# Optimization experiments

Measured on AMD Instinct MI355X. Metric: run time of the kernel, lower is better.

Reference implementation:

```python
import math
import jax
import jax.numpy as jnp
from jax import lax

D_MODEL = 2048
BATCH = 1
SEQ = 8192
DEPTH = 2

CTX_LEN = 256
GRID_W = 64
N_MIXERS = 2
N_RWKV = (DEPTH + N_MIXERS - 1) // N_MIXERS
N_HYENA = DEPTH // N_MIXERS
RWKV_HEAD = 64
RWKV_HEADS = D_MODEL // RWKV_HEAD
DECAY_LORA = 96
ICLR_LORA = 96
GATE_LORA = 256
GN_EPS = 64e-5
L2_EPS = 1e-12
HYENA_EMB = 33
HYENA_WIDTH = 64
HYENA_TARGET = 1e-2
HYENA_PCT_SHORT = 0.3
HYENA_PCT_LONG = 1.5
HYENA_MAX_DECAY = math.log(HYENA_TARGET) / HYENA_PCT_SHORT
HYENA_MIN_DECAY = math.log(HYENA_TARGET) / HYENA_PCT_LONG
FFN_HIDDEN = int(math.ceil(8 * D_MODEL / 3 / 256)) * 256
RMS_EPS = 1e-6
F32 = jnp.float32


def rms_norm(x, g):
    x32 = x.astype(F32)
    y = x32 * lax.rsqrt(jnp.mean(x32 * x32, axis=-1, keepdims=True) + RMS_EPS)
    return y.astype(x.dtype) * g


def modulate(h, shift, scale):
    return h * (1 + scale) + shift


def swiglu(h, w1, w3, w2):
    return (jax.nn.silu(h @ w1) * (h @ w3)) @ w2


def seq_shift(h):
    half = h.shape[-1] // 2
    prev = jnp.pad(h[:, :-1, :half], ((0, 0), (1, 0), (0, 0)))
    nxt = jnp.pad(h[:, 1:, half:], ((0, 0), (0, 1), (0, 0)))
    return jnp.concatenate([prev, nxt], axis=-1)


def grid_shift(h):
    B, L, D = h.shape
    rows = L // GRID_W
    g = h.reshape(B, rows, GRID_W, D)
    q = D // 4
    left = jnp.pad(g[:, :, :-1, :q], ((0, 0), (0, 0), (1, 0), (0, 0)))
    right = jnp.pad(g[:, :, 1:, q:2 * q], ((0, 0), (0, 0), (0, 1), (0, 0)))
    up = jnp.pad(g[:, :-1, :, 2 * q:3 * q], ((0, 0), (1, 0), (0, 0), (0, 0)))
    down = jnp.pad(g[:, 1:, :, 3 * q:], ((0, 0), (0, 1), (0, 0), (0, 0)))
    return jnp.concatenate([left, right, up, down], axis=-1).reshape(B, L, D)


def rwkv7_inputs(h, hs, p):
    B, L, D = h.shape
    H, N = RWKV_HEADS, RWKV_HEAD
    xx = hs - h
    xr, xw, xk, xv, xa, xg = [h + xx * p["mu"][m] for m in range(6)]
    r = (xr @ p["w_r"]).reshape(B, L, H, N).astype(F32)
    k = (xk @ p["w_k"]).reshape(B, L, H, N).astype(F32)
    v = (xv @ p["w_v"]).reshape(B, L, H, N).astype(F32)
    kk = k * p["k_k"].reshape(H, N)
    kk = kk / jnp.maximum(jnp.linalg.norm(kk, axis=-1, keepdims=True), L2_EPS)
    dirs = []
    for d in range(2):
        w_log = -jax.nn.softplus(-(p["w0"][d] + jnp.tanh(xw @ p["w1"][d]) @ p["w2"][d]).astype(F32)) - 0.5
        decay = jnp.exp(-jnp.exp(w_log)).reshape(B, L, H, N)
        a = jax.nn.sigmoid((p["a0"][d] + (xa @ p["a1"][d]) @ p["a2"][d]).astype(F32)).reshape(B, L, H, N)
        k_d = k * (1 + (a - 1) * p["k_a"].reshape(H, N))
        dirs.append((decay, k_d, kk * a))
    return {"r": r, "v": v, "kk": kk, "xg": xg, "dirs": dirs}


def wkv7_scan(r, decay, k, v, kk, b, s0, reverse):
    def step(s, inp):
        r_t, w_t, k_t, v_t, kk_t, b_t = inp
        sa = jnp.einsum("bhvk,bhk->bhv", s, -kk_t)
        s = s * w_t[:, :, None, :] + sa[..., None] * b_t[:, :, None, :] + v_t[..., None] * k_t[:, :, None, :]
        return s, jnp.einsum("bhvk,bhk->bhv", s, r_t)
    xs = tuple(jnp.moveaxis(t, 1, 0) for t in (r, decay, k, v, kk, b))
    s_fin, ys = lax.scan(step, s0, xs, reverse=reverse)
    return jnp.moveaxis(ys, 0, 1), s_fin


def rwkv7_readout(y, q, p, dtype):
    B, L, H, N = y.shape
    mean = jnp.mean(y, axis=-1, keepdims=True)
    var = jnp.mean(jnp.square(y - mean), axis=-1, keepdims=True)
    yn = ((y - mean) * lax.rsqrt(var + GN_EPS)).reshape(B, L, H * N) * p["lnx_w"] + p["lnx_b"]
    k_both = q["dirs"][0][1] + q["dirs"][1][1]
    bonus = jnp.sum(q["r"] * k_both * p["r_k"], axis=-1, keepdims=True) * q["v"]
    g = jax.nn.sigmoid(q["xg"] @ p["g1"]) @ p["g2"]
    return ((yn + bonus.reshape(B, L, H * N)) * g).astype(dtype) @ p["w_o"]


def rwkv7_mixer(hc, hl, p, ctx_out):
    B = hl.shape[0]
    qc = rwkv7_inputs(hc, seq_shift(hc), p)
    ql = rwkv7_inputs(hl, grid_shift(hl), p)
    s_zero = jnp.zeros((B, RWKV_HEADS, RWKV_HEAD, RWKV_HEAD), F32)
    yc_sum = 0.0
    yl_sum = 0.0
    for d, reverse in enumerate((False, True)):
        decay_c, k_c, b_c = qc["dirs"][d]
        yc, s_c = wkv7_scan(qc["r"], decay_c, k_c, qc["v"], qc["kk"], b_c, s_zero, reverse)
        decay_l, k_l, b_l = ql["dirs"][d]
        yl, _ = wkv7_scan(ql["r"], decay_l, k_l, ql["v"], ql["kk"], b_l, s_c, reverse)
        yc_sum = yc_sum + yc
        yl_sum = yl_sum + yl
    out_l = rwkv7_readout(yl_sum, ql, p, hl.dtype)
    out_c = rwkv7_readout(yc_sum, qc, p, hc.dtype) if ctx_out else None
    return out_l, out_c


def centred_conv3(u, w, b):
    up = jnp.pad(u, ((0, 0), (1, 1), (0, 0)))
    return up[:, :-2] * w[0] + up[:, 1:-1] * w[1] + up[:, 2:] * w[2] + b


def hyena_filter(L, p):
    t = jnp.linspace(0.0, 1.0, L, dtype=F32)[:, None]
    bands = (HYENA_EMB - 1) // 2
    w = 2 * math.pi * jnp.arange(L, dtype=F32)[:, None] / L
    f = jnp.linspace(1e-4, bands - 1, bands, dtype=F32)[None, :]
    z = jnp.concatenate([t, jnp.cos(f * w), -jnp.sin(f * w)], axis=-1)
    act = lambda u: jnp.sin(p["freq"] * u)
    hid = act(z @ p["f_w0"] + p["f_b0"])
    hid = act(hid @ p["f_w1"] + p["f_b1"])
    hid = act(hid @ p["f_w2"] + p["f_b2"])
    h = (hid @ p["f_wout"]).astype(F32)
    deltas = jnp.abs(jnp.linspace(HYENA_MIN_DECAY, HYENA_MAX_DECAY, D_MODEL, dtype=F32))
    window = jnp.exp(-t * deltas)
    h_fwd = h[:, :D_MODEL] * window
    h_bwd = h[:, D_MODEL:] * window
    return jnp.concatenate([h_fwd, jnp.zeros((1, D_MODEL), F32), h_bwd[:0:-1]], axis=0)


def long_conv(u, filt):
    L = u.shape[1]
    n = 2 * L
    u_f = jnp.fft.rfft(u.astype(F32), n=n, axis=1)
    f_f = jnp.fft.rfft(filt, n=n, axis=0)
    return jnp.fft.irfft(u_f * f_f[None], n=n, axis=1)[:, :L].astype(u.dtype)


def hyena_mixer(h, p):
    L = h.shape[1]
    u = centred_conv3(h @ p["in_w"] + p["in_b"], p["short_w"], p["short_b"])
    x0, x1, v = jnp.split(u, 3, axis=-1)
    v = v * x1
    v = long_conv(v, hyena_filter(L, p)) + v * p["bias"]
    return (v * x0) @ p["out_w"] + p["out_b"]


def setup_inputs(seed: int = 0) -> dict:
    key = jax.random.key(seed)
    ks = iter(jax.random.split(key, 64))
    nrm = lambda shape, std: jax.random.normal(next(ks), shape, F32) * std
    uni = lambda shape, lo, hi: jax.random.uniform(next(ks), shape, F32, lo, hi)
    D, F, H, N = D_MODEL, FFN_HIDDEN, RWKV_HEADS, RWKV_HEAD
    A, Bh, W = N_RWKV, N_HYENA, HYENA_WIDTH
    return {
        "x": nrm((BATCH, SEQ, D), 1.0),
        "c": nrm((BATCH, D), 1.0),
        "ctx": nrm((BATCH, CTX_LEN, D), 1.0),
        "c_ctx": nrm((D,), 1.0),
        "ada_w": nrm((DEPTH, D, 6 * D), D ** -0.5),
        "ada_b": nrm((DEPTH, 6 * D), 0.02),
        "norm1_g": 1.0 + nrm((DEPTH, D), 0.02),
        "norm2_g": 1.0 + nrm((DEPTH, D), 0.02),
        "ffn_w1": nrm((DEPTH, D, F), D ** -0.5),
        "ffn_w3": nrm((DEPTH, D, F), D ** -0.5),
        "ffn_w2": nrm((DEPTH, F, D), F ** -0.5),
        "rw_mu": uni((A, 6, D), 0.0, 1.0),
        "rw_w_r": nrm((A, D, D), D ** -0.5),
        "rw_w_k": nrm((A, D, D), D ** -0.5),
        "rw_w_v": nrm((A, D, D), D ** -0.5),
        "rw_w_o": nrm((A, D, D), D ** -0.5),
        "rw_w0": uni((A, 2, D), -6.0, -1.0),
        "rw_w1": nrm((A, 2, D, DECAY_LORA), D ** -0.5),
        "rw_w2": nrm((A, 2, DECAY_LORA, D), 0.1 * DECAY_LORA ** -0.5),
        "rw_a0": nrm((A, 2, D), 0.1),
        "rw_a1": nrm((A, 2, D, ICLR_LORA), D ** -0.5),
        "rw_a2": nrm((A, 2, ICLR_LORA, D), 0.1 * ICLR_LORA ** -0.5),
        "rw_g1": nrm((A, D, GATE_LORA), D ** -0.5),
        "rw_g2": nrm((A, GATE_LORA, D), GATE_LORA ** -0.5),
        "rw_k_k": 0.85 + nrm((A, D), 0.02),
        "rw_k_a": 1.0 + nrm((A, D), 0.02),
        "rw_r_k": nrm((A, H, N), 0.1),
        "rw_lnx_w": 1.0 + nrm((A, D), 0.02),
        "rw_lnx_b": nrm((A, D), 0.02),
        "hy_in_w": nrm((Bh, D, 3 * D), D ** -0.5),
        "hy_in_b": nrm((Bh, 3 * D), 0.02),
        "hy_short_w": nrm((Bh, 3, 3 * D), 3 ** -0.5),
        "hy_short_b": nrm((Bh, 3 * D), 0.02),
        "hy_f_w0": nrm((Bh, HYENA_EMB, W), HYENA_EMB ** -0.5),
        "hy_f_b0": nrm((Bh, W), 0.1),
        "hy_f_w1": nrm((Bh, W, W), W ** -0.5),
        "hy_f_b1": nrm((Bh, W), 0.1),
        "hy_f_w2": nrm((Bh, W, W), W ** -0.5),
        "hy_f_b2": nrm((Bh, W), 0.1),
        "hy_f_freq": 1.0 + nrm((Bh, W), 0.02),
        "hy_f_wout": nrm((Bh, W, 2 * D), 0.005),
        "hy_bias": nrm((Bh, D), 1.0),
        "hy_out_w": nrm((Bh, D, D), D ** -0.5),
        "hy_out_b": nrm((Bh, D), 0.02),
        "final_g": 1.0 + nrm((D,), 0.02),
    }


def reference(x, c, ctx, c_ctx, ada_w, ada_b, norm1_g, norm2_g, ffn_w1, ffn_w3, ffn_w2,
              rw_mu, rw_w_r, rw_w_k, rw_w_v, rw_w_o, rw_w0, rw_w1, rw_w2, rw_a0, rw_a1, rw_a2,
              rw_g1, rw_g2, rw_k_k, rw_k_a, rw_r_k, rw_lnx_w, rw_lnx_b,
              hy_in_w, hy_in_b, hy_short_w, hy_short_b, hy_f_w0, hy_f_b0, hy_f_w1, hy_f_b1,
              hy_f_w2, hy_f_b2, hy_f_freq, hy_f_wout, hy_bias, hy_out_w, hy_out_b, final_g):
    s_lat = jax.nn.silu(c)
    s_ctx = jax.nn.silu(c_ctx)[None]
    xl, xc = x, ctx
    for i in range(DEPTH):
        is_rwkv = i % N_MIXERS == 0
        j = i // N_MIXERS
        ctx_later = any(k % N_MIXERS == 0 for k in range(i + 1, DEPTH))
        need_ctx = is_rwkv or ctx_later
        sh1, sc1, gt1, sh2, sc2, gt2 = jnp.split((s_lat @ ada_w[i] + ada_b[i])[:, None, :], 6, axis=-1)
        hl = modulate(rms_norm(xl, norm1_g[i]), sh1, sc1)
        if need_ctx:
            csh1, csc1, cgt1, csh2, csc2, cgt2 = jnp.split((s_ctx @ ada_w[i] + ada_b[i])[:, None, :], 6, axis=-1)
            hc = modulate(rms_norm(xc, norm1_g[i]), csh1, csc1)
        if is_rwkv:
            p = {"mu": rw_mu[j], "w_r": rw_w_r[j], "w_k": rw_w_k[j], "w_v": rw_w_v[j], "w_o": rw_w_o[j],
                 "w0": rw_w0[j], "w1": rw_w1[j], "w2": rw_w2[j], "a0": rw_a0[j], "a1": rw_a1[j],
                 "a2": rw_a2[j], "g1": rw_g1[j], "g2": rw_g2[j], "k_k": rw_k_k[j], "k_a": rw_k_a[j],
                 "r_k": rw_r_k[j], "lnx_w": rw_lnx_w[j], "lnx_b": rw_lnx_b[j]}
            yl, yc = rwkv7_mixer(hc, hl, p, ctx_later)
# ... rest of the reference not shown
```

## Files before the change

### kernel.hip

```cpp
#include <hip/hip_runtime.h>
#include <hip/hip_cooperative_groups.h>
#include <cstdio>
#include <cstdint>
namespace cg = cooperative_groups;

#define LAS __attribute__((address_space(3)))
typedef unsigned short bf16_t;
typedef short bf16x8 __attribute__((ext_vector_type(8)));
typedef float f32x4 __attribute__((ext_vector_type(4)));
typedef float f32x2 __attribute__((ext_vector_type(2)));
typedef unsigned u32x4 __attribute__((ext_vector_type(4)));
typedef unsigned u32x2 __attribute__((ext_vector_type(2)));

constexpr int D = 2048, L = 8192, CT = 256, MT = L + CT, FF = 5632, NH = 32, HN = 64;
constexpr int NTHR = 512;
constexpr size_t MiB = 1u << 20;
constexpr size_t WS_MOD = 0;
constexpr size_t WS_RSTD = 256 * 1024;
constexpr size_t WS_TW1 = 320 * 1024;
constexpr size_t WS_TW2 = 384 * 1024;
constexpr size_t WS_TBL = 512 * 1024;
constexpr size_t WS_BAR = 768 * 1024;
constexpr size_t WS_HIDP = 1 * MiB;
constexpr size_t WS_WOUTP = 5 * MiB;
// ... 414 lines not shown
        const unsigned gen = old / nloc;
        if (old + 1u == (gen + 1u) * nloc) {
            __builtin_amdgcn_fence(__ATOMIC_RELEASE, "agent");
            asm volatile("s_waitcnt vmcnt(0)" ::: "memory");
            const unsigned og = xb_add(&bar[XB_TOP], 1u);
            const unsigned tg = og / nx;
            if (og + 1u == (tg + 1u) * nx) xb_add(&bar[XB_TOPGEN], 1u);
            else XB_SPIN(xb_ld(&bar[XB_TOPGEN]) == tg, bar);
            __builtin_amdgcn_fence(__ATOMIC_ACQUIRE, "agent");
            xb_add(&bar[XB_XGEN(b.x)], 1u);
            asm volatile("s_waitcnt vmcnt(0)" ::: "memory");
        } else {
            XB_SPIN(xb_ld(&bar[XB_XGEN(b.x)]) == gen, bar);
            __builtin_amdgcn_fence(__ATOMIC_ACQUIRE, "agent");
            asm volatile("s_waitcnt vmcnt(0)" ::: "memory");
        }
    }
    __syncthreads();
}

__global__ void __launch_bounds__(NTHR, 2) mega(Args a) {
    extern __shared__ __attribute__((aligned(16))) unsigned char lds_raw[];
    cg::grid_group grid = cg::this_grid();
    LAS unsigned char* lds = (LAS unsigned char*)lds_raw;
    LAS float* smf = (LAS float*)lds_raw;
    const int G = gridDim.x, bid = blockIdx.x, NGW = G * 8;
    const size_t GT = (size_t)G * NTHR;
#define PH_VARS const int tid = otid(), lane = tid & 63, wave = __builtin_amdgcn_readfirstlane(tid >> 6); const int gw = bid * 8 + wave; const size_t gtid = (size_t)bid * NTHR + tid; (void)lane; (void)gw; (void)gtid; (void)wave;
#define MOD ((float*)(a.ws + WS_MOD))
#define RSTD ((float*)(a.ws + WS_RSTD))
#define TW1 ((f32x2*)(a.ws + WS_TW1))
#define TW2 ((f32x2*)(a.ws + WS_TW2))
#define HIDP ((bf16_t*)(a.ws + WS_HIDP))
#define WOUTP ((bf16_t*)(a.ws + WS_WOUTP))
#define WCAT ((bf16_t*)(a.ws + WS_WCAT))
#define W2CAT ((bf16_t*)(a.ws + WS_W2CAT))
#define WO ((bf16_t*)(a.ws + WS_WO))
#define WF13_0 ((bf16_t*)(a.ws + WS_WF13_0))
#define WF2_0 ((bf16_t*)(a.ws + WS_WF2_0))
#define XM ((bf16_t*)(a.ws + WS_XM))
#define Y0 ((bf16_t*)(a.ws + WS_Y0))
#define Y1 ((bf16_t*)(a.ws + WS_Y1))
#define AO ((bf16_t*)(a.ws + WS_AO))
#define RB ((bf16_t*)(a.ws + WS_RB))
#define VB ((bf16_t*)(a.ws + WS_VB))
#define KF ((float*)(a.ws + WS_KF))
#define L1B ((bf16_t*)(a.ws + WS_L1))
#define DEC ((float*)(a.ws + WS_DEC))
#define ASB ((bf16_t*)(a.ws + WS_ASB))
#define GB ((bf16_t*)(a.ws + WS_GB))
#define WHYIN ((bf16_t*)(a.ws + WS_WHYIN))
#define WHYOUT ((bf16_t*)(a.ws + WS_WHYOUT))
#define WF13_1 ((bf16_t*)(a.ws + WS_WF13_1))
#define WF2_1 ((bf16_t*)(a.ws + WS_WF2_1))
#define A2 ((bf16_t*)(a.ws + WS_A2))
#define UPRE ((bf16_t*)(a.ws + WS_UPRE))
#define HID ((bf16_t*)(a.ws + WS_HID))
#define ZT ((float*)(a.ws + WS_ZT))
#define FILT ((float*)(a.ws + WS_FILT))
#define VVT ((float*)(a.ws + WS_VVT))
#define X0T ((float*)(a.ws + WS_X0T))
#define XL (a.out)
#define IN(k) ldp_(tbl, k)

    volatile LAS unsigned* xb_st = (volatile LAS unsigned*)(lds_raw + XB_LDS_OFF);
    if (threadIdx.x < 4) xb_st[threadIdx.x] = 0u;
    __syncthreads();
    const XcdBarrier xbar = xcd_barrier_post((unsigned*)(a.ws + WS_BAR), xb_st);
#define GRID_BAR() xcd_barrier(xbar)
    unsigned long long* tbl = (unsigned long long*)(a.ws + WS_TBL) + (size_t)blockIdx.x * 64;
    if (threadIdx.x == 0) {
#pragma unroll
        for (int i = 0; i < 45; ++i) tbl[i] = (unsigned long long)a.in[i];
    }
    __syncthreads();
    for (int rep_ = 0; rep_ < 1 + (int)((REPMASK >> 0) & 1u); ++rep_) { PH_VARS
        const float* cv = IN(1); const float* ccv = IN(3); const float* W = IN(4); const float* Bv = IN(5);
        for (int i = tid; i < D; i += NTHR) { const float v = cv[i]; smf[i] = v / (1.f + expf(-v)); const float w = ccv[i]; smf[D + i] = w / (1.f + expf(-w)); }
        __syncthreads();
        LAS float* red = smf + 2 * D;
        for (int cb = bid; cb < 256; cb += G) {
            const int col0 = cb * 48, c4 = tid % 12, rg = tid / 12;
            if (rg < 42) {
                f32x4 aL0 = (f32x4){0.f, 0.f, 0.f, 0.f}, aC0 = aL0, aL1 = aL0;
                const float* w0p = W + col0 + 4 * c4; const float* w1p = W + (size_t)D * 12288 + col0 + 4 * c4;
#pragma unroll 6
                for (int r = rg; r < D; r += 42) {
                    const f32x4 x0 = *(const f32x4*)(w0p + (size_t)r * 12288), x1 = *(const f32x4*)(w1p + (size_t)r * 12288);
                    const float sl = smf[r], sc = smf[D + r];
                    aL0 += x0 * sl; aC0 += x0 * sc; aL1 += x1 * sl;
                }
#pragma unroll
                for (int j = 0; j < 4; ++j) { red[(0 * 42 + rg) * 48 + 4 * c4 + j] = aL0[j]; red[(1 * 42 + rg) * 48 + 4 * c4 + j] = aC0[j]; red[(2 * 42 + rg) * 48 + 4 * c4 + j] = aL1[j]; }
            }
            __syncthreads();
            if (tid < 144) { const int which = tid / 48, cl = tid % 48; float s = 0.f;
                for (int q = 0; q < 42; ++q) s += red[(which * 42 + q) * 48 + cl];
                s += Bv[(which == 2 ? 12288 : 0) + col0 + cl]; MOD[which * 12288 + col0 + cl] = s; }
            __syncthreads();
        }
    }
    for (int rep_ = 0; rep_ < 1 + (int)((REPMASK >> 0) & 1u); ++rep_) { PH_VARS
        const float* xin_ = IN(0); const float* cin_ = IN(2);
        for (int r = gw; r < MT; r += NGW) { const float* src = r < L ? xin_ + (size_t)r * D : cin_ + (size_t)(r - L) * D; float s = 0.f;
#pragma unroll
            for (int j = 0; j < 8; ++j) { const f32x4 v = *(const f32x4*)(src + 4 * lane + 256 * j); s += v.x * v.x + v.y * v.y + v.z * v.z + v.w * v.w; }
            s = wave_sum(s); if (lane == 0) RSTD[r] = 1.0f / sqrtf(s * (1.f / D) + 1e-6f); }
    }
    for (int rep_ = 0; rep_ < 1 + (int)((REPMASK >> 0) & 1u); ++rep_) { PH_VARS
        for (size_t k = gtid; k < 8192; k += GT) { const float t1 = (float)k * (1.f / 4096.f), t2 = (float)k * (1.f / 8192.f);
            TW1[k] = (f32x2){cospif(t1), -sinpif(t1)}; TW2[k] = (f32x2){cospif(t2), -sinpif(t2)}; }
    }
    if (a.ws == nullptr) grid.sync();
    GRID_BAR();

    for (int rep_ = 0; rep_ < 1 + (int)((REPMASK >> 1) & 1u); ++rep_) { PH_VARS
      if (wave >= 4) {
        const size_t gtid4 = (size_t)bid * 256 + (tid - 256), GT4 = (size_t)G * 256;
        for (size_t i = gtid4; i < (size_t)2 * 64 * D / 8; i += GT4) { const size_t e = i * 8; const int blk = (int)(e / (64 * D)); const size_t off = e % (64 * D);
            *(u32x4*)(WCAT + (size_t)(blk == 0 ? 6336 : 6592) * D + off) = (u32x4){0u, 0u, 0u, 0u}; }
        const float* w2 = IN(18); const float* a2 = IN(21); const float* g2 = IN(23);
#pragma unroll 4
        for (size_t i = gtid4; i < (size_t)10240 * 256; i += GT4) { const int n = (int)(i % 10240), k = (int)(i / 10240); float v = 0.f;
            if (n < 8192) { const int nn = n & 4095, d = nn >> 11, c = nn & 2047, kk = k - 96 * d; const float* src = n < 4096 ? w2 : a2;
                if (kk >= 0 && kk < 96) v = src[((size_t)d * 96 + kk) * D + c]; }
            else v = g2[(size_t)k * D + (n - 8192)];
            W2CAT[(size_t)n * 256 + k] = f2bf(v); }
        LAS float* scr = smf + (wave - 4) * (64 * 33);
        constexpr int I_SQ = 32 * 64, I_L = 32 * 3, I_G1 = 32 * 8, I_F = 32 * 176, I_F2 = 88 * 64;
        constexpr int NIT = 3 * I_SQ + 4 * I_L + I_G1; (void)I_F; (void)I_F2;
        for (int it = bid * 4 + (wave - 4); it < NIT; it += G * 4) {
            int r = it;
            if (r < I_SQ) { transpose_mat(IN(12), D, WCAT, D, 0, 0, r, scr, lane); continue; } r -= I_SQ;
            if (r < I_SQ) { transpose_mat(IN(13), D, WCAT, D, 0, 2048, r, scr, lane); continue; } r -= I_SQ;
            if (r < I_SQ) { transpose_mat(IN(14), D, WCAT, D, 0, 4096, r, scr, lane); continue; } r -= I_SQ;
            if (r < I_L) { transpose_mat(IN(17), 96, WCAT, D, 0, 6144, r, scr, lane); continue; } r -= I_L;
            if (r < I_L) { transpose_mat(IN(17) + (size_t)D * 96, 96, WCAT, D, 0, 6240, r, scr, lane); continue; } r -= I_L;
            if (r < I_L) { transpose_mat(IN(20), 96, WCAT, D, 0, 6400, r, scr, lane); continue; } r -= I_L;
            if (r < I_L) { transpose_mat(IN(20) + (size_t)D * 96, 96, WCAT, D, 0, 6496, r, scr, lane); continue; } r -= I_L;
            transpose_mat(IN(22), 256, WCAT, D, 0, 6656, r, scr, lane);
        }
      } else
      for (int hh = 0; hh < 2; ++hh) {
        const int c0 = tid * 4 + 1024 * hh; const float* g1 = IN(6); const float* mu = IN(11); const float* xin_ = IN(0); const float* cin_ = IN(2);
        const f32x4 gv = *(const f32x4*)(g1 + c0);
        const f32x4 scL = *(const f32x4*)(MOD + 2048 + c0), shL = *(const f32x4*)(MOD + c0);
        const f32x4 scC = *(const f32x4*)(MOD + 12288 + 2048 + c0), shC = *(const f32x4*)(MOD + 12288 + c0);
        const f32x4 AL = gv * (scL + 1.f), AC = gv * (scC + 1.f);
        f32x4 muv[6];
#pragma unroll
        for (int m = 0; m < 6; ++m) muv[m] = *(const f32x4*)(mu + m * D + c0);
        const int q = c0 >> 9;
        for (int t0 = bid; t0 < MT; t0 += 3 * G) {
            f32x4 xv[3], xn[3]; float rs[3], rn[3]; bool vld[3], latv[3]; int tt[3];
#pragma unroll
            for (int j = 0; j < 3; ++j) {
                int t = t0 + j * G; if (t >= MT) t = t0; tt[j] = t;
                const bool lat = t < L; int tn = t; bool valid;
                if (lat) { const int col = t & 63, row = t >> 6;
                    if (q == 0) { valid = col > 0; tn = t - 1; } else if (q == 1) { valid = col < 63; tn = t + 1; } else if (q == 2) { valid = row > 0; tn = t - 64; } else { valid = row < 127; tn = t + 64; } }
                else { const int i = t - L; if (q < 2) { valid = i > 0; tn = t - 1; } else { valid = i < CT - 1; tn = t + 1; } }
                if (!valid) tn = t;
                const float* xp = lat ? xin_ + (size_t)t * D : cin_ + (size_t)(t - L) * D;
                const float* xq = lat ? xin_ + (size_t)tn * D : cin_ + (size_t)(tn - L) * D;
                xv[j] = *(const f32x4*)(xp + c0); xn[j] = *(const f32x4*)(xq + c0); rs[j] = RSTD[t]; rn[j] = RSTD[tn]; vld[j] = valid; latv[j] = lat;
            }
#pragma unroll
            for (int j = 0; j < 3; ++j) {
                if (j > 0 && t0 + j * G >= MT) continue;
                const f32x4 Am = latv[j] ? AL : AC, Sh = latv[j] ? shL : shC;
                const f32x4 h = xv[j] * rs[j] * Am + Sh;
                f32x4 hs = xn[j] * rn[j] * Am + Sh; if (!vld[j]) hs = (f32x4){0.f, 0.f, 0.f, 0.f};
                const f32x4 xx = hs - h;
#pragma unroll
                for (int m = 0; m < 6; ++m) { const f32x4 v = h + xx * muv[m]; u32x2 o; o.x = pk2(v.x, v.y); o.y = pk2(v.z, v.w);
                    *(u32x2*)(XM + (size_t)m * ((size_t)MT * D) + (size_t)tt[j] * D + c0) = o; }
            }
        }
      }
    }
    GRID_BAR();
// ... 102 lines not shown
                    for (int ph = 0; ph < 2; ++ph) {
                        int r = ((c - 1 + ph) * G + bid) * 4 + (wave - 4);
                        if (r >= 0 && r < SC_NIT && (ph == 1 || c > 0)) {
                            const float* Wsrc; bf16_t* Wdst; int Nn, ldt, rowmode = 0, row_off = 0;
                            if (r < SC_IF) { Wsrc = IN(8); Wdst = WF13_0; Nn = FF; ldt = D; rowmode = 1; }
                            else if ((r -= SC_IF) < SC_IF) { Wsrc = IN(9); Wdst = WF13_0; Nn = FF; ldt = D; rowmode = 1; row_off = 128; }
                            else if ((r -= SC_IF) < SC_IF2) { Wsrc = IN(10); Wdst = WF2_0; Nn = D; ldt = FF; }
                            else if ((r -= SC_IF2) < SC_IIN) { Wsrc = IN(29); Wdst = WHYIN; Nn = 6144; ldt = D; }
                            else if ((r -= SC_IIN) < SC_ISQ) { Wsrc = IN(42); Wdst = WHYOUT; Nn = D; ldt = D; }
                            else if ((r -= SC_ISQ) < SC_IF) { Wsrc = IN(8) + (size_t)D * FF; Wdst = WF13_1; Nn = FF; ldt = D; rowmode = 1; }
                            else if ((r -= SC_IF) < SC_IF) { Wsrc = IN(9) + (size_t)D * FF; Wdst = WF13_1; Nn = FF; ldt = D; rowmode = 1; row_off = 128; }
                            else if ((r -= SC_IF) < SC_IF2) { Wsrc = IN(10) + (size_t)FF * D; Wdst = WF2_1; Nn = D; ldt = FF; }
                            else { r -= SC_IF2; Wsrc = IN(15); Wdst = WO; Nn = D; ldt = D; }
                            const int nblk = Nn / 32, kb = r / nblk, nbq = r % nblk, k0 = 64 * kb, n0 = 32 * nbq;
                            const int drow0 = rowmode == 0 ? row_off + n0 : (n0 >> 7) * 256 + (n0 & 127) + row_off;
                            if (ph == 0) transpose_finish(Wdst, ldt, drow0, k0, scr, lane, tvs); else transpose_load(Wsrc, Nn, k0, n0, lane, tvs);
                        }
                    }
                    if (c + 1 < NCH) SCAN_STAGE((c + 1) & 1);
                } else {
                    const LAS float* B = smf + (c & 1) * BUFSZ + 4 * cgp; const LAS float* Bv = smf + (c & 1) * BUFSZ + 10240 + rl;
                    LAS float* yb = ybuf + (c & 1) * 4096 + rl * 8 + (cgp & 7);
                    f32x4 kk = *(const LAS f32x4*)(B), w = *(const LAS f32x4*)(B + 2048), bb = *(const LAS f32x4*)(B + 4096), kd = *(const LAS f32x4*)(B + 6144), rr = *(const LAS f32x4*)(B + 8192);
                    float vt = Bv[0];
#pragma unroll 4
                    for (int i = 0; i < TC; ++i) {
                        const int in = (i + 1 < TC) ? i + 1 : i;
                        const f32x4 kk_n = *(const LAS f32x4*)(B + in * 64), w_n = *(const LAS f32x4*)(B + 2048 + in * 64), bb_n = *(const LAS f32x4*)(B + 4096 + in * 64);
                        const f32x4 kd_n = *(const LAS f32x4*)(B + 6144 + in * 64), rr_n = *(const LAS f32x4*)(B + 8192 + in * 64); const float vt_n = Bv[in * 16];
                        f32x2 pp = s01 * (f32x2){kk.x, kk.y}; pp = s23 * (f32x2){kk.z, kk.w} + pp;
                        float p = pp.x + pp.y; p = red16(p); const float sa = -p;
                        const f32x2 vk01 = (f32x2){kd.x, kd.y} * vt, vk23 = (f32x2){kd.z, kd.w} * vt;
                        s01 = s01 * (f32x2){w.x, w.y} + ((f32x2){bb.x, bb.y} * sa + vk01);
                        s23 = s23 * (f32x2){w.z, w.w} + ((f32x2){bb.z, bb.w} * sa + vk23);
                        f32x2 yy = s01 * (f32x2){rr.x, rr.y}; yy = s23 * (f32x2){rr.z, rr.w} + yy;
                        { float yp = yy.x + yy.y; yp += dpp<0x128>(yp); yb[i * 128] = yp; }
                        kk = kk_n; w = w_n; bb = bb_n; kd = kd_n; rr = rr_n; vt = vt_n;
                    }
                }
                __syncthreads();
            }
            if (tid >= 256) SCAN_FLUSH(NCH - 1);
            __syncthreads();
#undef SCAN_FLUSH
#undef SCAN_ROW
#undef SCAN_LOAD
#undef SCAN_STAGE
#undef SCAN_LOAD1
#undef SCAN_STAGE1
        }
    }
    GRID_BAR();

    for (int rep_ = 0; rep_ < 1 + (int)((REPMASK >> 5) & 1u); ++rep_) { PH_VARS
        const float* k_a = IN(25); const float* r_k = IN(26); const float* lw = IN(27); const float* lb = IN(28);
        for (int task = gw; task < L * 8; task += NGW) {
            const int t = task >> 3, c = (task & 7) * 256 + lane * 4; const size_t o = (size_t)t * D + c;
            const u32x2 y0b = *(const u32x2*)(Y0 + o), y1b = *(const u32x2*)(Y1 + o);
            const f32x4 y = (f32x4){bflo(y0b.x), bfhi(y0b.x), bflo(y0b.y), bfhi(y0b.y)} + (f32x4){bflo(y1b.x), bfhi(y1b.x), bflo(y1b.y), bfhi(y1b.y)};
            const float mean = red16(y.x + y.y + y.z + y.w) * (1.f / 64.f); const f32x4 dl = y - mean;
            const float var = red16(dl.x * dl.x + dl.y * dl.y + dl.z * dl.z + dl.w * dl.w) * (1.f / 64.f);
            const f32x4 yn = dl * (1.0f / sqrtf(var + 64e-5f)) * *(const f32x4*)(lw + c) + *(const f32x4*)(lb + c);
            const u32x2 rb = *(const u32x2*)(RB + o), vb = *(const u32x2*)(VB + o), gb = *(const u32x2*)(GB + o);
            const u32x2 a0b = *(const u32x2*)(ASB + (size_t)t * 4096 + c), a1b = *(const u32x2*)(ASB + (size_t)t * 4096 + D + c);
            const f32x4 k = *(const f32x4*)(KF + o), ka = *(const f32x4*)(k_a + c), rk = *(const f32x4*)(r_k + c);
            const f32x4 r = (f32x4){bflo(rb.x), bfhi(rb.x), bflo(rb.y), bfhi(rb.y)}, v = (f32x4){bflo(vb.x), bfhi(vb.x), bflo(vb.y), bfhi(vb.y)};
            const f32x4 gg = (f32x4){bflo(gb.x), bfhi(gb.x), bflo(gb.y), bfhi(gb.y)};
            const f32x4 a0 = (f32x4){bflo(a0b.x), bfhi(a0b.x), bflo(a0b.y), bfhi(a0b.y)}, a1 = (f32x4){bflo(a1b.x), bfhi(a1b.x), bflo(a1b.y), bfhi(a1b.y)};
            const f32x4 kb = k * ((a0 + a1 - 2.f) * ka + 2.f); const f32x4 pr = r * kb * rk;
            const float bs = red16(pr.x + pr.y + pr.z + pr.w);
            const f32x4 ov = (yn + v * bs) * gg; u32x2 w; w.x = pk2(ov.x, ov.y); w.y = pk2(ov.z, ov.w);
            *(u32x2*)(AO + o) = w;
        }
    }
    GRID_BAR();
    for (int rep_ = 0; rep_ < 1 + (int)((REPMASK >> 6) & 1u); ++rep_) { PH_VARS
        pg8::Gemm g{AO, WO, L, D, D, 0, 0}; pg8::StaticOrder S; S.init(L, D, G, bid);
        pg8::EpiRes E{IN(0), XL, MOD + 2 * 2048, nullptr};
        pg8::gemm_phase<pg8::EpiRes>(lds, g, S, E);
    }
    GRID_BAR();

#define NORM_ROWS(SRC, GAMMA, SC, SH, DST) do { const float* _srcb = (SRC); const float* _gm = (GAMMA); const float* _sc = (SC); const float* _sh = (SH); bf16_t* _dst = (DST); \
        for (int r = gw; r < L; r += 4 * NGW) { f32x4 va[4][8]; float sq[4]; \
            _Pragma("unroll") for (int k = 0; k < 4; ++k) { const int rk = (r + k * NGW < L) ? r + k * NGW : r; const float* srck = _srcb + (size_t)rk * D; \
                _Pragma("unroll") for (int j = 0; j < 8; ++j) va[k][j] = *(const f32x4*)(srck + 4 * lane + 256 * j); } \
            _Pragma("unroll") for (int k = 0; k < 4; ++k) { float s_ = 0.f; \
                _Pragma("unroll") for (int j = 0; j < 8; ++j) s_ += va[k][j].x * va[k][j].x + va[k][j].y * va[k][j].y + va[k][j].z * va[k][j].z + va[k][j].w * va[k][j].w; \
                sq[k] = s_; } \
            _Pragma("unroll") for (int o_ = 1; o_ < 64; o_ <<= 1) { _Pragma("unroll") for (int k = 0; k < 4; ++k) sq[k] += __shfl_xor(sq[k], o_); } \
            _Pragma("unroll") for (int k = 0; k < 4; ++k) sq[k] = 1.0f / sqrtf(sq[k] * (1.f / D) + 1e-6f); \
            _Pragma("unroll") for (int j = 0; j < 8; ++j) { const int c = 4 * lane + 256 * j; const f32x4 gv = *(const f32x4*)(_gm + c), sc = *(const f32x4*)(_sc + c), sh = *(const f32x4*)(_sh + c); \
                const f32x4 gs = gv * (sc + 1.f); \
                _Pragma("unroll") for (int k = 0; k < 4; ++k) { if (r + k * NGW < L) { const f32x4 o = va[k][j] * sq[k] * gs + sh; u32x2 w; w.x = pk2(o.x, o.y); w.y = pk2(o.z, o.w); \
                    *(u32x2*)(_dst + (size_t)(r + k * NGW) * D + c) = w; } } } } } while (0)

    for (int rep_ = 0; rep_ < 1 + (int)((REPMASK >> 7) & 1u); ++rep_) { PH_VARS
        NORM_ROWS(XL, IN(7), MOD + 4 * 2048, MOD + 3 * 2048, A2);
    }
    GRID_BAR();
    for (int rep_ = 0; rep_ < 1 + (int)((REPMASK >> 8) & 1u); ++rep_) { PH_VARS
        pg8::Gemm g{A2, WF13_0, L, 2 * FF, D, 0, 0}; pg8::StaticOrder S; S.init(L, 2 * FF, G, bid);
        pg8::EpiSwi E{HID};
        pg8::gemm_phase<pg8::EpiSwi>(lds, g, S, E);
        { const int ntile = (L / 256) * (2 * FF / 256), nbig = ntile - (ntile / G) * G;
          int Gf = G, cf = bid; bool act = true;
          if (nbig > 0 && nbig < G) { Gf = G - nbig; cf = bid - nbig; act = bid >= nbig; }
          if (act) { pg8::Gemm gf{WOUTP, HIDP, 4096, L, 256, 0, 0}; pg8::StaticOrder Sf; Sf.init(4096, L, Gf, cf);
              pg8::EpiFilt Ef{FILT};
              pg8::gemm_phase<pg8::EpiFilt>(lds, gf, Sf, Ef); } }
    }
    GRID_BAR();
    for (int rep_ = 0; rep_ < 1 + (int)((REPMASK >> 9) & 1u); ++rep_) { PH_VARS
        pg8::Gemm g{HID, WF2_0, L, D, FF, 0, 0}; pg8::StaticOrder S; S.init(L, D, G, bid);
        pg8::EpiRes E{XL, XL, MOD + 5 * 2048, nullptr};
        pg8::gemm_phase<pg8::EpiRes>(lds, g, S, E);
    }
    GRID_BAR();

    for (int rep_ = 0; rep_ < 1 + (int)((REPMASK >> 10) & 1u); ++rep_) { PH_VARS NORM_ROWS(XL, IN(6) + D, MOD + 2 * 12288 + 2048, MOD + 2 * 12288, A2); }
    GRID_BAR();
    for (int rep_ = 0; rep_ < 1 + (int)((REPMASK >> 11) & 1u); ++rep_) { PH_VARS
        { pg8::Gemm g{A2, WHYIN, L, 3 * D, D, 0, 0}; pg8::StaticOrder S; S.init(L, 3 * D, G, bid);
          pg8::EpiBf16B E{UPRE, 3 * D, IN(30)};
          pg8::gemm_phase<pg8::EpiBf16B>(lds, g, S, E); }
    }
    GRID_BAR();
    for (int rep_ = 0; rep_ < 1 + (int)((REPMASK >> 12) & 1u); ++rep_) { PH_VARS
        const float* sw = IN(31); const float* sb = IN(32);
        LAS float* sx0 = smf; LAS float* svv = smf + 64 * 65;
        for (int tile = bid; tile < 128 * 32; tile += G) {
            const int tt = tile >> 5, ctile = tile & 31, t0 = tt * 64, cbase = ctile * 64;
            const int tl = tid >> 4, c4 = (tid & 15) * 4;
#pragma unroll
            for (int half = 0; half < 2; ++half) {
                const int t = t0 + half * 32 + tl; f32x4 u3[3];
#pragma unroll
                for (int gI = 0; gI < 3; ++gI) { const int col = gI * D + cbase + c4;
                    const f32x4 wA = *(const f32x4*)(sw + col), wB = *(const f32x4*)(sw + 3 * D + col), wC = *(const f32x4*)(sw + 6 * D + col), bb = *(const f32x4*)(sb + col);
#define LDU4(tt_) ({ const u32x2 _u = *(const u32x2*)(UPRE + (size_t)(tt_) * (3 * D) + col); (f32x4){bflo(_u.x), bfhi(_u.x), bflo(_u.y), bfhi(_u.y)}; })
                    f32x4 acc = bb + LDU4(t) * wB;
                    if (t > 0) acc += LDU4(t - 1) * wA;
                    if (t < L - 1) acc += LDU4(t + 1) * wC;
#undef LDU4
                    u3[gI] = acc; }
                const f32x4 vv = u3[2] * u3[1];
#pragma unroll
                for (int j = 0; j < 4; ++j) { sx0[(c4 + j) * 65 + half * 32 + tl] = u3[0][j]; svv[(c4 + j) * 65 + half * 32 + tl] = vv[j]; }
            }
            __syncthreads();
            { const int c = tid >> 3, t8 = (tid & 7) * 8; f32x4 o0, o1, p0, p1;
#pragma unroll
              for (int j = 0; j < 4; ++j) { o0[j] = sx0[c * 65 + t8 + j]; o1[j] = sx0[c * 65 + t8 + 4 + j]; p0[j] = svv[c * 65 + t8 + j]; p1[j] = svv[c * 65 + t8 + 4 + j]; }
              const size_t o = (size_t)(cbase + c) * L + t0 + t8;
              *(f32x4*)(X0T + o) = o0; *(f32x4*)(X0T + o + 4) = o1; *(f32x4*)(VVT + o) = p0; *(f32x4*)(VVT + o + 4) = p1; }
            __syncthreads();
        }
    }
    GRID_BAR();
    for (int rep_ = 0; rep_ < 1 + (int)((REPMASK >> 13) & 1u); ++rep_) { PH_VARS
        constexpr int M = 8192;
        LAS f32x2* Fz = (LAS f32x2*)lds_raw; LAS f32x2* Sz = Fz + M; LAS f32x2* TWL = Sz + M;
        const float* hbias = IN(41);
        for (int e = tid; e < 2048; e += NTHR) TWL[e] = TW1[e];
        __syncthreads();
#define CMUL(a, b) ((a) * (b).xx + (a).yx * (f32x2){-(b).y, (b).y})
#define CMULC(a, b) ((a) * (b).xx + (a).yx * (f32x2){(b).y, -(b).y})
        f32x2 nf[8], nb[8], ns[8];
#define FFT_PREFETCH(chn) do { const float* fwd_ = FILT + (size_t)(chn) * L; const float* bwd_ = FILT + (size_t)(D + (chn)) * L; const float* sig_ = VVT + (size_t)(chn) * L; const float* x0_ = X0T + (size_t)(chn) * L; \
            _Pragma("unroll") for (int u = 0; u < 8; ++u) { const int m = tid + 512 * u, idx = 8192 - 2 * m; \
                nf[u] = *(const f32x2*)(fwd_ + 2 * m); ns[u] = *(const f32x2*)(sig_ + 2 * m); (void)x0_; \
                nb[u].x = (idx == 8192) ? 0.f : bwd_[idx == 8192 ? 0 : idx]; nb[u].y = bwd_[idx - 1]; } } while (0)
        for (int ch = bid; ch < D; ch += G) {
            FFT_PREFETCH(ch);
#pragma unroll
            for (int u = 0; u < 8; ++u) { const int m = tid + 512 * u; Fz[m] = nf[u]; Fz[4096 + m] = nb[u]; Sz[m] = ns[u]; Sz[4096 + m] = (f32x2){0.f, 0.f}; }
            __syncthreads();
#pragma nounroll
            for (int R = 1; R <= 1024; R <<= 2) {
                f32x2 xf[4][4], xs[4][4];
#pragma unroll
                for (int u = 0; u < 4; ++u)
#pragma unroll
                    for (int q = 0; q < 4; ++q) { xf[u][q] = Fz[tid + 512 * u + 2048 * q]; xs[u][q] = Sz[tid + 512 * u + 2048 * q]; }
                __syncthreads();
#pragma unroll
                for (int u = 0; u < 4; ++u) { const int i = tid + 512 * u; const f32x2 w1 = TWL[i & ~(R - 1)]; const f32x2 w2 = CMUL(w1, w1); const f32x2 w3 = CMUL(w2, w1);
#define FWD_BF(XX, DST) do { const f32x2 t0 = XX[u][0] + XX[u][2], t1 = XX[u][0] - XX[u][2], t2 = XX[u][1] + XX[u][3], t3 = XX[u][1] - XX[u][3]; \
                        const f32x2 rot = t3.yx * (f32x2){1.f, -1.f}; const f32x2 y0 = t0 + t2, y2r = t0 - t2, y1r = t1 + rot, y3r = t1 - rot; \
                        const f32x2 y1 = CMUL(y1r, w1), y2 = CMUL(y2r, w2), y3 = CMUL(y3r, w3); \
                        *(LAS f32x4*)(DST + 4 * i) = (f32x4){y0.x, y0.y, y1.x, y1.y}; *(LAS f32x4*)(DST + 4 * i + 2) = (f32x4){y2.x, y2.y, y3.x, y3.y}; } while (0)
                    FWD_BF(xf, Fz); FWD_BF(xs, Sz);
#undef FWD_BF
// ... 44 lines not shown
            }
            __syncthreads();
            {
                f32x4 xs[8];
#pragma unroll
                for (int u = 0; u < 8; ++u) xs[u] = *(const LAS f32x4*)(Sz + 2 * (tid + 512 * u));
                __syncthreads();
#pragma unroll
                for (int u = 0; u < 8; ++u) { const int i = tid + 512 * u; Sz[i] = (f32x2){xs[u].x + xs[u].z, xs[u].y + xs[u].w}; Sz[i + 4096] = (f32x2){xs[u].x - xs[u].z, xs[u].y - xs[u].w}; }
                __syncthreads();
            }
            f32x2 cs[8], cx[8];
            { const float* sig_ = VVT + (size_t)ch * L; const float* x0_ = X0T + (size_t)ch * L;
#pragma unroll
              for (int u = 0; u < 8; ++u) { cs[u] = *(const f32x2*)(sig_ + 2 * (tid + 512 * u)); cx[u] = *(const f32x2*)(x0_ + 2 * (tid + 512 * u)); } }
#pragma nounroll
            for (int R = 1024; R >= 1; R >>= 2) {
                f32x4 xa[4], xb[4];
#pragma unroll
                for (int u = 0; u < 4; ++u) { xa[u] = *(const LAS f32x4*)(Sz + 4 * (tid + 512 * u)); xb[u] = *(const LAS f32x4*)(Sz + 4 * (tid + 512 * u) + 2); }
                __syncthreads();
#pragma unroll
                for (int u = 0; u < 4; ++u) { const int i = tid + 512 * u; const f32x2 w1 = TWL[i & ~(R - 1)]; const f32x2 w2 = CMUL(w1, w1); const f32x2 w3 = CMUL(w2, w1);
                    const f32x2 a0 = (f32x2){xa[u].x, xa[u].y}, r1 = (f32x2){xa[u].z, xa[u].w}, r2 = (f32x2){xb[u].x, xb[u].y}, r3 = (f32x2){xb[u].z, xb[u].w};
                    const f32x2 a1 = CMULC(r1, w1), a2 = CMULC(r2, w2), a3 = CMULC(r3, w3);
                    const f32x2 t0 = a0 + a2, t1 = a0 - a2, t2 = a1 + a3, t3 = a1 - a3;
                    const f32x2 rot = t3.yx * (f32x2){1.f, -1.f}; Sz[i] = t0 + t2; Sz[i + 2048] = t1 - rot; Sz[i + 4096] = t0 - t2; Sz[i + 6144] = t1 + rot; }
                __syncthreads();
            }
            { const float hb = hbias[ch]; float* zp = ZT + (size_t)ch * L;
#pragma unroll
              for (int u = 0; u < 8; ++u) { const int m = tid + 512 * u; const f32x2 z = Sz[m];
                  f32x2 o; o.x = (z.x * (1.f / M) + cs[u].x * hb) * cx[u].x; o.y = (z.y * (1.f / M) + cs[u].y * hb) * cx[u].y; *(f32x2*)(zp + 2 * m) = o; } }
            __syncthreads();
        }
#undef FFT_PREFETCH
#undef CMUL
#undef CMULC
    }
    GRID_BAR();
    for (int rep_ = 0; rep_ < 1 + (int)((REPMASK >> 14) & 1u); ++rep_) { PH_VARS
        LAS float* st = smf;
        for (int tile = bid; tile < 32 * 32; tile += G) {
            const int tt = tile >> 5, ctile = tile & 31, t0 = tt * 256, cbase = ctile * 64;
            { const int c = tid >> 3, t8 = (tid & 7) * 8; f32x4 v0[4], v1[4];
#pragma unroll
              for (int q = 0; q < 4; ++q) { const size_t o = (size_t)(cbase + c) * L + t0 + 64 * q + t8; v0[q] = *(const f32x4*)(ZT + o); v1[q] = *(const f32x4*)(ZT + o + 4); }
#pragma unroll
              for (int q = 0; q < 4; ++q)
#pragma unroll
                for (int j = 0; j < 4; ++j) { st[c * 257 + 64 * q + t8 + j] = v0[q][j]; st[c * 257 + 64 * q + t8 + 4 + j] = v1[q][j]; } }
            __syncthreads();
#pragma unroll
            for (int q = 0; q < 4; ++q) { const int tl = 64 * q + (tid >> 3), c8 = (tid & 7) * 8; u32x4 w;
              w.x = pk2(st[(c8 + 0) * 257 + tl], st[(c8 + 1) * 257 + tl]); w.y = pk2(st[(c8 + 2) * 257 + tl], st[(c8 + 3) * 257 + tl]);
              w.z = pk2(st[(c8 + 4) * 257 + tl], st[(c8 + 5) * 257 + tl]); w.w = pk2(st[(c8 + 6) * 257 + tl], st[(c8 + 7) * 257 + tl]);
              *(u32x4*)(A2 + (size_t)(t0 + tl) * D + cbase + c8) = w; }
            __syncthreads();
        }
    }
    GRID_BAR();
    for (int rep_ = 0; rep_ < 1 + (int)((REPMASK >> 15) & 1u); ++rep_) { PH_VARS
        pg8::Gemm g{A2, WHYOUT, L, D, D, 0, 0}; pg8::StaticOrder S; S.init(L, D, G, bid);
        pg8::EpiRes E{XL, XL, MOD + 2 * 12288 + 2 * 2048, IN(43)};
        pg8::gemm_phase<pg8::EpiRes>(lds, g, S, E);
    }
    GRID_BAR();
    for (int rep_ = 0; rep_ < 1 + (int)((REPMASK >> 16) & 1u); ++rep_) { PH_VARS NORM_ROWS(XL, IN(7) + D, MOD + 2 * 12288 + 4 * 2048, MOD + 2 * 12288 + 3 * 2048, A2); }
    GRID_BAR();
    for (int rep_ = 0; rep_ < 1 + (int)((REPMASK >> 17) & 1u); ++rep_) { PH_VARS
        pg8::Gemm g{A2, WF13_1, L, 2 * FF, D, 0, 0}; pg8::StaticOrder S; S.init(L, 2 * FF, G, bid);
        pg8::EpiSwi E{HID};
        pg8::gemm_phase<pg8::EpiSwi>(lds, g, S, E);
    }
    GRID_BAR();
    for (int rep_ = 0; rep_ < 1 + (int)((REPMASK >> 18) & 1u); ++rep_) { PH_VARS
        pg8::Gemm g{HID, WF2_1, L, D, FF, 0, 0}; pg8::StaticOrder S; S.init(L, D, G, bid);
        pg8::EpiRes E{XL, XL, MOD + 2 * 12288 + 5 * 2048, nullptr};
        pg8::gemm_phase<pg8::EpiRes>(lds, g, S, E);
    }
    GRID_BAR();
    for (int rep_ = 0; rep_ < 1 + (int)((REPMASK >> 19) & 1u); ++rep_) { PH_VARS
        const float* fg = IN(44);
        for (int r = gw; r < L; r += 4 * NGW) { f32x4 va[4][8]; float sq[4];
#pragma unroll
            for (int k = 0; k < 4; ++k) { const int rk = (r + k * NGW < L) ? r + k * NGW : r; const float* srck = XL + (size_t)rk * D;
#pragma unroll
                for (int j = 0; j < 8; ++j) va[k][j] = *(const f32x4*)(srck + 4 * lane + 256 * j); }
#pragma unroll
            for (int k = 0; k < 4; ++k) { float s_ = 0.f;
#pragma unroll
                for (int j = 0; j < 8; ++j) s_ += va[k][j].x * va[k][j].x + va[k][j].y * va[k][j].y + va[k][j].z * va[k][j].z + va[k][j].w * va[k][j].w;
                sq[k] = s_; }
#pragma unroll
            for (int o_ = 1; o_ < 64; o_ <<= 1) {
#pragma unroll
                for (int k = 0; k < 4; ++k) sq[k] += __shfl_xor(sq[k], o_); }
#pragma unroll
            for (int k = 0; k < 4; ++k) sq[k] = 1.0f / sqrtf(sq[k] * (1.f / D) + 1e-6f);
#pragma unroll
            for (int j = 0; j < 8; ++j) { const int c = 4 * lane + 256 * j; const f32x4 gv = *(const f32x4*)(fg + c);
#pragma unroll
                for (int k = 0; k < 4; ++k) if (r + k * NGW < L) *(f32x4*)(XL + (size_t)(r + k * NGW) * D + c) = va[k][j] * sq[k] * gv; } }
    }
}

extern "C" void kernel_launch(void* const* d_in, const int* in_sizes, int n_in, void* d_out, int out_size, void* d_ws, size_t ws_size, hipStream_t stream) {
    constexpr int LDS_BYTES = LDS_TOTAL;
    static int grid_blocks = 0;
    if (!grid_blocks) {
        int dev = 0, cus = 0, per_cu = 0;
        hipGetDevice(&dev);
        hipDeviceGetAttribute(&cus, hipDeviceAttributeMultiprocessorCount, dev);
        hipFuncSetAttribute((const void*)mega, hipFuncAttributeMaxDynamicSharedMemorySize, LDS_BYTES);
        hipOccupancyMaxActiveBlocksPerMultiprocessor(&per_cu, (const void*)mega, NTHR, LDS_BYTES);
        if (per_cu < 1) per_cu = 1;
        grid_blocks = cus * per_cu;
        if (grid_blocks > 256) grid_blocks = 256;
        if (ws_size < WS_NEED || n_in != 45) fprintf(stderr, "kernel_launch: ws %zu (need %zu), n_in %d\n", ws_size, (size_t)WS_NEED, n_in);
    }
    (void)hipMemsetAsync((char*)d_ws + WS_BAR, 0, XCD_BAR_WORDS * 4, stream);
    Args a{};
    for (int i = 0; i < 45; ++i) a.in[i] = (const float*)d_in[i];
    a.out = (float*)d_out; a.ws = (unsigned char*)d_ws;
    void* args[] = {&a};
    hipError_t e = hipLaunchCooperativeKernel((const void*)mega, dim3(grid_blocks), dim3(NTHR), args, LDS_BYTES, stream);
    if (e != hipSuccess) fprintf(stderr, "cooperative launch failed: %s (grid %d)\n", hipGetErrorString(e), grid_blocks);
}
```

Before: 3.466 ms.

## Defer layer-1 adaLN modulation GEMV into idle filter-GEMM blocks; shrink norm row batching

The layer-1 modulation GEMV, which reads a large fp32 weight slab, moves out of the startup phase. It now runs on the blocks that handle the Hyena filter GEMM tail inside the first FFN phase, so it overlaps with work that otherwise leaves some blocks idle. The startup GEMV now only computes the layer-0 latent and context outputs. Separately, the RMSNorm+modulate rows drop from four rows per wave to two, and the final norm to one row per wave, which cuts register pressure and may raise occupancy at the cost of less memory-level parallelism per wave.

```diff
diff --git a/kernel.hip b/kernel.hip
--- a/kernel.hip
+++ b/kernel.hip
@@ -520,21 +520,21 @@
         for (int cb = bid; cb < 256; cb += G) {
             const int col0 = cb * 48, c4 = tid % 12, rg = tid / 12;
             if (rg < 42) {
-                f32x4 aL0 = (f32x4){0.f, 0.f, 0.f, 0.f}, aC0 = aL0, aL1 = aL0;
-                const float* w0p = W + col0 + 4 * c4; const float* w1p = W + (size_t)D * 12288 + col0 + 4 * c4;
-#pragma unroll 6
+                f32x4 aL0 = (f32x4){0.f, 0.f, 0.f, 0.f}, aC0 = aL0;
+                const float* w0p = W + col0 + 4 * c4;
+#pragma unroll 7
                 for (int r = rg; r < D; r += 42) {
-                    const f32x4 x0 = *(const f32x4*)(w0p + (size_t)r * 12288), x1 = *(const f32x4*)(w1p + (size_t)r * 12288);
+                    const f32x4 x0 = *(const f32x4*)(w0p + (size_t)r * 12288);
                     const float sl = smf[r], sc = smf[D + r];
-                    aL0 += x0 * sl; aC0 += x0 * sc; aL1 += x1 * sl;
+                    aL0 += x0 * sl; aC0 += x0 * sc;
                 }
 #pragma unroll
-                for (int j = 0; j < 4; ++j) { red[(0 * 42 + rg) * 48 + 4 * c4 + j] = aL0[j]; red[(1 * 42 + rg) * 48 + 4 * c4 + j] = aC0[j]; red[(2 * 42 + rg) * 48 + 4 * c4 + j] = aL1[j]; }
+                for (int j = 0; j < 4; ++j) { red[(0 * 42 + rg) * 48 + 4 * c4 + j] = aL0[j]; red[(1 * 42 + rg) * 48 + 4 * c4 + j] = aC0[j]; }
             }
             __syncthreads();
-            if (tid < 144) { const int which = tid / 48, cl = tid % 48; float s = 0.f;
+            if (tid < 96) { const int which = tid / 48, cl = tid % 48; float s = 0.f;
                 for (int q = 0; q < 42; ++q) s += red[(which * 42 + q) * 48 + cl];
-                s += Bv[(which == 2 ? 12288 : 0) + col0 + cl]; MOD[which * 12288 + col0 + cl] = s; }
+                s += Bv[col0 + cl]; MOD[which * 12288 + col0 + cl] = s; }
             __syncthreads();
         }
     }
@@ -803,18 +803,14 @@
     GRID_BAR();
 
 #define NORM_ROWS(SRC, GAMMA, SC, SH, DST) do { const float* _srcb = (SRC); const float* _gm = (GAMMA); const float* _sc = (SC); const float* _sh = (SH); bf16_t* _dst = (DST); \
-        for (int r = gw; r < L; r += 4 * NGW) { f32x4 va[4][8]; float sq[4]; \
-            _Pragma("unroll") for (int k = 0; k < 4; ++k) { const int rk = (r + k * NGW < L) ? r + k * NGW : r; const float* srck = _srcb + (size_t)rk * D; \
-                _Pragma("unroll") for (int j = 0; j < 8; ++j) va[k][j] = *(const f32x4*)(srck + 4 * lane + 256 * j); } \
-            _Pragma("unroll") for (int k = 0; k < 4; ++k) { float s_ = 0.f; \
-                _Pragma("unroll") for (int j = 0; j < 8; ++j) s_ += va[k][j].x * va[k][j].x + va[k][j].y * va[k][j].y + va[k][j].z * va[k][j].z + va[k][j].w * va[k][j].w; \
-                sq[k] = s_; } \
-            _Pragma("unroll") for (int o_ = 1; o_ < 64; o_ <<= 1) { _Pragma("unroll") for (int k = 0; k < 4; ++k) sq[k] += __shfl_xor(sq[k], o_); } \
-            _Pragma("unroll") for (int k = 0; k < 4; ++k) sq[k] = 1.0f / sqrtf(sq[k] * (1.f / D) + 1e-6f); \
+        for (int r = gw; r < L; r += 2 * NGW) { const int rb = r + NGW; const bool hb = rb < L; const float* srca = _srcb + (size_t)r * D; const float* srcb = _srcb + (size_t)(hb ? rb : r) * D; \
+            f32x4 va[8], vb[8]; float sa = 0.f, sb = 0.f; \
+            _Pragma("unroll") for (int j = 0; j < 8; ++j) { va[j] = *(const f32x4*)(srca + 4 * lane + 256 * j); vb[j] = *(const f32x4*)(srcb + 4 * lane + 256 * j); } \
+            _Pragma("unroll") for (int j = 0; j < 8; ++j) { sa += va[j].x * va[j].x + va[j].y * va[j].y + va[j].z * va[j].z + va[j].w * va[j].w; sb += vb[j].x * vb[j].x + vb[j].y * vb[j].y + vb[j].z * vb[j].z + vb[j].w * vb[j].w; } \
+            sa = wave_sum(sa); sb = wave_sum(sb); const float rsa = 1.0f / sqrtf(sa * (1.f / D) + 1e-6f), rsb = 1.0f / sqrtf(sb * (1.f / D) + 1e-6f); \
             _Pragma("unroll") for (int j = 0; j < 8; ++j) { const int c = 4 * lane + 256 * j; const f32x4 gv = *(const f32x4*)(_gm + c), sc = *(const f32x4*)(_sc + c), sh = *(const f32x4*)(_sh + c); \
-                const f32x4 gs = gv * (sc + 1.f); \
-                _Pragma("unroll") for (int k = 0; k < 4; ++k) { if (r + k * NGW < L) { const f32x4 o = va[k][j] * sq[k] * gs + sh; u32x2 w; w.x = pk2(o.x, o.y); w.y = pk2(o.z, o.w); \
-                    *(u32x2*)(_dst + (size_t)(r + k * NGW) * D + c) = w; } } } } } while (0)
+                const f32x4 gs = gv * (sc + 1.f); const f32x4 oa = va[j] * rsa * gs + sh, ob = vb[j] * rsb * gs + sh; u32x2 wa, wb; wa.x = pk2(oa.x, oa.y); wa.y = pk2(oa.z, oa.w); wb.x = pk2(ob.x, ob.y); wb.y = pk2(ob.z, ob.w); \
+                *(u32x2*)(_dst + (size_t)r * D + c) = wa; if (hb) *(u32x2*)(_dst + (size_t)rb * D + c) = wb; } } } while (0)
 
     for (int rep_ = 0; rep_ < 1 + (int)((REPMASK >> 7) & 1u); ++rep_) { PH_VARS
         NORM_ROWS(XL, IN(7), MOD + 4 * 2048, MOD + 3 * 2048, A2);
@@ -829,7 +825,25 @@
           if (nbig > 0 && nbig < G) { Gf = G - nbig; cf = bid - nbig; act = bid >= nbig; }
           if (act) { pg8::Gemm gf{WOUTP, HIDP, 4096, L, 256, 0, 0}; pg8::StaticOrder Sf; Sf.init(4096, L, Gf, cf);
               pg8::EpiFilt Ef{FILT};
-              pg8::gemm_phase<pg8::EpiFilt>(lds, gf, Sf, Ef); } }
+              pg8::gemm_phase<pg8::EpiFilt>(lds, gf, Sf, Ef);
+              { const float* cv = IN(1); const float* W1 = IN(4) + (size_t)D * 12288; const float* Bv1 = IN(5) + 12288;
+                __syncthreads();
+                for (int i = tid; i < D; i += NTHR) { const float v = cv[i]; smf[i] = v / (1.f + expf(-v)); }
+                __syncthreads();
+                LAS float* red = smf + D;
+                for (int cb = cf; cb < 256; cb += Gf) {
+                    const int col0 = cb * 48, c4 = tid % 12, rg = tid / 12;
+                    if (rg < 42) { f32x4 aL1 = (f32x4){0.f, 0.f, 0.f, 0.f}; const float* w1p = W1 + col0 + 4 * c4;
+#pragma unroll 7
+                        for (int r = rg; r < D; r += 42) aL1 += *(const f32x4*)(w1p + (size_t)r * 12288) * smf[r];
+#pragma unroll
+                        for (int j = 0; j < 4; ++j) red[rg * 48 + 4 * c4 + j] = aL1[j]; }
+                    __syncthreads();
+                    if (tid < 48) { float s = 0.f;
+                        for (int q = 0; q < 42; ++q) s += red[q * 48 + tid];
+                        MOD[2 * 12288 + col0 + tid] = s + Bv1[col0 + tid]; }
+                    __syncthreads();
+                } } } }
     }
     GRID_BAR();
     for (int rep_ = 0; rep_ < 1 + (int)((REPMASK >> 9) & 1u); ++rep_) { PH_VARS
@@ -1040,26 +1054,12 @@
     GRID_BAR();
     for (int rep_ = 0; rep_ < 1 + (int)((REPMASK >> 19) & 1u); ++rep_) { PH_VARS
         const float* fg = IN(44);
-        for (int r = gw; r < L; r += 4 * NGW) { f32x4 va[4][8]; float sq[4];
-#pragma unroll
-            for (int k = 0; k < 4; ++k) { const int rk = (r + k * NGW < L) ? r + k * NGW : r; const float* srck = XL + (size_t)rk * D;
-#pragma unroll
-                for (int j = 0; j < 8; ++j) va[k][j] = *(const f32x4*)(srck + 4 * lane + 256 * j); }
-#pragma unroll
-            for (int k = 0; k < 4; ++k) { float s_ = 0.f;
-#pragma unroll
-                for (int j = 0; j < 8; ++j) s_ += va[k][j].x * va[k][j].x + va[k][j].y * va[k][j].y + va[k][j].z * va[k][j].z + va[k][j].w * va[k][j].w;
-                sq[k] = s_; }
-#pragma unroll
-            for (int o_ = 1; o_ < 64; o_ <<= 1) {
-#pragma unroll
-                for (int k = 0; k < 4; ++k) sq[k] += __shfl_xor(sq[k], o_); }
-#pragma unroll
-            for (int k = 0; k < 4; ++k) sq[k] = 1.0f / sqrtf(sq[k] * (1.f / D) + 1e-6f);
-#pragma unroll
-            for (int j = 0; j < 8; ++j) { const int c = 4 * lane + 256 * j; const f32x4 gv = *(const f32x4*)(fg + c);
-#pragma unroll
-                for (int k = 0; k < 4; ++k) if (r + k * NGW < L) *(f32x4*)(XL + (size_t)(r + k * NGW) * D + c) = va[k][j] * sq[k] * gv; } }
+        for (int r = gw; r < L; r += NGW) { float* src = XL + (size_t)r * D; f32x4 v[8]; float s = 0.f;
+#pragma unroll
+            for (int j = 0; j < 8; ++j) { v[j] = *(const f32x4*)(src + 4 * lane + 256 * j); s += v[j].x * v[j].x + v[j].y * v[j].y + v[j].z * v[j].z + v[j].w * v[j].w; }
+            s = wave_sum(s); const float rs = 1.0f / sqrtf(s * (1.f / D) + 1e-6f);
+#pragma unroll
+            for (int j = 0; j < 8; ++j) { const int c = 4 * lane + 256 * j; const f32x4 gv = *(const f32x4*)(fg + c); *(f32x4*)(src + c) = v[j] * rs * gv; } }
     }
 }
 
```

After: 3.453 ms. Within noise of the previous version (-0.4%).
